# Performance work log

Measured on AMD Instinct MI355X. Metric: run time of the kernel, lower is better.

The kernel has to match this reference:

```python
import jax, jax.numpy as jnp
from jax import lax

D_MODEL = 2048
BATCH = 16
SEQ = 2048
DEPTH = 1
DEC_BATCH = 32
DEC_SEQ = 32
PAST_LEN = 4096

D_MIX = D_MODEL
D_ATTN = D_MIX // 2
D_LRU = D_MIX - D_ATTN
HEAD_DIM = 128
N_HEADS = D_ATTN // HEAD_DIM
N_LRU_BLOCKS = 8
LRU_BLOCK = D_LRU // N_LRU_BLOCKS
CONV_W = 4
LRU_C = 8.0
Q_BLOCK = 128
SPLITS = (D_ATTN, 2 * D_ATTN, 3 * D_ATTN, 3 * D_ATTN + N_HEADS,
          4 * D_ATTN + N_HEADS, 4 * D_ATTN + N_HEADS + D_LRU)
D_IN = 4 * D_ATTN + N_HEADS + 2 * D_LRU
ALPHA = (2.0 * DEPTH) ** 0.25
BETA = (8.0 * DEPTH) ** -0.25
LN_EPS = 1e-5
RMS_EPS = 1e-6


F32 = jnp.float32


def project(x, w_in, b_f):
    B, T, _ = x.shape
    z = jnp.einsum('btd,de->bte', x, w_in)
    o = SPLITS
    q = z[..., :o[0]].reshape(B, T, N_HEADS, HEAD_DIM)
    k = z[..., o[0]:o[1]].reshape(B, T, N_HEADS, HEAD_DIM)
    v = z[..., o[1]:o[2]].reshape(B, T, N_HEADS, HEAD_DIM)
    logf = jax.nn.log_sigmoid((z[..., o[2]:o[3]] + b_f).astype(F32))
    g_a = z[..., o[3]:o[4]]
    x_l = z[..., o[4]:o[5]]
    g_l = z[..., o[5]:]
    return q, k, v, logf, g_a, x_l, g_l


def fox_prompt(q, k, v, logf):
    B, S = q.shape[:2]
    scale = HEAD_DIM ** -0.5
    c = jnp.cumsum(logf, axis=1)
    cT = jnp.transpose(c, (0, 2, 1))
    nb = S // Q_BLOCK
    qb = jnp.transpose(q.reshape(B, nb, Q_BLOCK, N_HEADS, HEAD_DIM), (1, 0, 2, 3, 4))
    cb = jnp.transpose(c.reshape(B, nb, Q_BLOCK, N_HEADS), (1, 0, 3, 2))
    kpos = jnp.arange(S)

    def one_block(args):
        i, qi, ci = args
        s = jnp.einsum('bqhd,bkhd->bhqk', qi, k).astype(F32) * scale
        s = s + (ci[..., :, None] - cT[..., None, :])
        qpos = i * Q_BLOCK + jnp.arange(Q_BLOCK)
        mask = kpos[None, :] <= qpos[:, None]
        s = jnp.where(mask, s, -jnp.inf)
        p = jax.nn.softmax(s, axis=-1)
        return jnp.einsum('bhqk,bkhd->bqhd', p.astype(v.dtype), v)

    out = lax.map(one_block, (jnp.arange(nb), qb, cb))
    return jnp.transpose(out, (1, 0, 2, 3, 4)).reshape(B, S, N_HEADS, HEAD_DIM)


def fox_sample(q, k, v, logf, cache_k, cache_v, cache_logf):
    P = cache_k.shape[1]
    T = q.shape[1]
    scale = HEAD_DIM ** -0.5
    c_past = jnp.cumsum(cache_logf.astype(F32), axis=1)
    c_new = c_past[:, -1:, :] + jnp.cumsum(logf, axis=1)
    c_all = jnp.concatenate([c_past, c_new], axis=1)
    k_all = jnp.concatenate([cache_k, k.astype(cache_k.dtype)], axis=1)
    v_all = jnp.concatenate([cache_v, v.astype(cache_v.dtype)], axis=1)
    s = jnp.einsum('bqhd,bkhd->bhqk', q, k_all).astype(F32) * scale
    s = s + (jnp.transpose(c_new, (0, 2, 1))[..., :, None] - jnp.transpose(c_all, (0, 2, 1))[..., None, :])
    kpos = jnp.arange(P + T)
    qpos = P + jnp.arange(T)
    s = jnp.where(kpos[None, :] <= qpos[:, None], s, -jnp.inf)
    p = jax.nn.softmax(s, axis=-1)
    return jnp.einsum('bhqk,bkhd->bqhd', p.astype(v_all.dtype), v_all)


def rglru_branch(x_l, conv_hist, h0, reset_first, conv_w, conv_b, w_r, b_r, w_i, b_i, lru_lambda):
    B, T, _ = x_l.shape
    xpad = jnp.concatenate([conv_hist.astype(x_l.dtype), x_l], axis=1)
    xc = conv_b + xpad[:, 0:T] * conv_w[0]
    for j in range(1, CONV_W):
        xc = xc + xpad[:, j:j + T] * conv_w[j]
    new_hist = xpad[:, T:]
    xb = xc.reshape(B, T, N_LRU_BLOCKS, LRU_BLOCK)
    r = jax.nn.sigmoid((jnp.einsum('btnj,njk->btnk', xb, w_r).reshape(B, T, D_LRU) + b_r).astype(F32))
    i = jax.nn.sigmoid((jnp.einsum('btnj,njk->btnk', xb, w_i).reshape(B, T, D_LRU) + b_i).astype(F32))
    log_a = -LRU_C * r * jax.nn.softplus(-lru_lambda.astype(F32))
    a = jnp.exp(log_a)
    mult = jnp.sqrt(-jnp.expm1(2.0 * log_a))
    if reset_first:
        mult = jnp.where((jnp.arange(T) == 0)[None, :, None], 1.0, mult)
    u = mult * i * xc.astype(F32)

    def step(h, au):
        a_t, u_t = au
        h = a_t * h + u_t
        return h, h

    h_T, hs = lax.scan(step, h0.astype(F32), (jnp.swapaxes(a, 0, 1), jnp.swapaxes(u, 0, 1)))
    return jnp.swapaxes(hs, 0, 1).astype(x_l.dtype), h_T, new_hist


def group_rms(y, g, n_groups):
    B, T, D = y.shape
    yg = y.astype(F32).reshape(B, T, n_groups, D // n_groups)
    yg = yg * lax.rsqrt(jnp.mean(jnp.square(yg), axis=-1, keepdims=True) + RMS_EPS)
    return yg.reshape(B, T, D) * g.astype(F32)


def mix_and_norm(x, attn, lru, g_a, g_l, g_attn, g_lru, w_out, ln_g, ln_b):
    B, T, _ = x.shape
    ya = group_rms(attn.reshape(B, T, D_ATTN), g_attn, N_HEADS) * jax.nn.silu(g_a.astype(F32))
    yl = group_rms(lru, g_lru, N_LRU_BLOCKS) * jax.nn.silu(g_l.astype(F32))
    ycat = jnp.concatenate([ya, yl], axis=-1).astype(x.dtype)
    out = jnp.einsum('bte,ed->btd', ycat, w_out)
    h = ALPHA * x.astype(F32) + out.astype(F32)
    mu = jnp.mean(h, axis=-1, keepdims=True)
    var = jnp.mean(jnp.square(h - mu), axis=-1, keepdims=True)
    return ((h - mu) * lax.rsqrt(var + LN_EPS) * ln_g + ln_b).astype(x.dtype)


def setup_inputs(seed: int = 0) -> dict:
    key = jax.random.key(seed)
    ks = jax.random.split(key, 22)
    nrm = jax.random.normal
    x_prompt = nrm(ks[0], (BATCH, SEQ, D_MODEL), F32)
    x_sample = nrm(ks[1], (DEC_BATCH, DEC_SEQ, D_MODEL), F32)
    cache_k = nrm(ks[2], (DEPTH, DEC_BATCH, PAST_LEN, N_HEADS, HEAD_DIM), F32)
    cache_v = nrm(ks[3], (DEPTH, DEC_BATCH, PAST_LEN, N_HEADS, HEAD_DIM), F32)
    head_bias = jnp.linspace(2.0, 7.0, N_HEADS, dtype=F32)
    cache_logf = jax.nn.log_sigmoid(nrm(ks[4], (DEPTH, DEC_BATCH, PAST_LEN, N_HEADS), F32) + head_bias)
    state_h = 0.5 * nrm(ks[5], (DEPTH, DEC_BATCH, D_LRU), F32)
    state_conv = nrm(ks[6], (DEPTH, DEC_BATCH, CONV_W - 1, D_LRU), F32)
    w_in = nrm(ks[7], (DEPTH, D_MODEL, D_IN), F32) * D_MODEL ** -0.5
    b_f = head_bias + 0.1 * nrm(ks[8], (DEPTH, N_HEADS), F32)
    conv_w = nrm(ks[9], (DEPTH, CONV_W, D_LRU), F32) * CONV_W ** -0.5
    conv_b = 0.01 * nrm(ks[10], (DEPTH, D_LRU), F32)
    w_r = nrm(ks[11], (DEPTH, N_LRU_BLOCKS, LRU_BLOCK, LRU_BLOCK), F32) * LRU_BLOCK ** -0.5
    b_r = 0.01 * nrm(ks[12], (DEPTH, D_LRU), F32)
    w_i = nrm(ks[13], (DEPTH, N_LRU_BLOCKS, LRU_BLOCK, LRU_BLOCK), F32) * LRU_BLOCK ** -0.5
    b_i = 0.01 * nrm(ks[14], (DEPTH, D_LRU), F32)
    a_target = jax.random.uniform(ks[15], (DEPTH, D_LRU), F32, minval=0.9, maxval=0.999)
    p = a_target ** (1.0 / LRU_C)
    lru_lambda = jnp.log(p) - jnp.log1p(-p)
    g_attn = 1.0 + 0.02 * nrm(ks[16], (DEPTH, D_ATTN), F32)
    g_lru = 1.0 + 0.02 * nrm(ks[17], (DEPTH, D_LRU), F32)
    w_out = nrm(ks[18], (DEPTH, D_MIX, D_MODEL), F32) * (D_MIX ** -0.5) * BETA
    ln_g = 1.0 + 0.02 * nrm(ks[19], (DEPTH, D_MODEL), F32)
    ln_b = 0.01 * nrm(ks[20], (DEPTH, D_MODEL), F32)
    return {'x_prompt': x_prompt, 'x_sample': x_sample, 'cache_k': cache_k, 'cache_v': cache_v,
            'cache_logf': cache_logf, 'state_h': state_h, 'state_conv': state_conv,
            'w_in': w_in, 'b_f': b_f, 'conv_w': conv_w, 'conv_b': conv_b, 'w_r': w_r, 'b_r': b_r,
            'w_i': w_i, 'b_i': b_i, 'lru_lambda': lru_lambda, 'g_attn': g_attn, 'g_lru': g_lru,
            'w_out': w_out, 'ln_g': ln_g, 'ln_b': ln_b}


def reference(x_prompt, x_sample, cache_k, cache_v, cache_logf, state_h, state_conv,
              w_in, b_f, conv_w, conv_b, w_r, b_r, w_i, b_i, lru_lambda,
              g_attn, g_lru, w_out, ln_g, ln_b):
    xp, xs = x_prompt, x_sample
    kp_l, vp_l, fp_l, hp_l, cp_l = [], [], [], [], []
    ks_l, vs_l, fs_l, hs_l, cs_l = [], [], [], [], []
    for l in range(DEPTH):
        lru_w = (conv_w[l], conv_b[l], w_r[l], b_r[l], w_i[l], b_i[l], lru_lambda[l])
        q, k, v, logf, g_a, x_l, g_l = project(xp, w_in[l], b_f[l])
        attn = fox_prompt(q, k, v, logf)
        hist0 = jnp.zeros((xp.shape[0], CONV_W - 1, D_LRU), xp.dtype)
        h0 = jnp.zeros((xp.shape[0], D_LRU), F32)
        lru, h_T, hist_T = rglru_branch(x_l, hist0, h0, True, *lru_w)
        kp_l.append(k); vp_l.append(v); fp_l.append(logf); hp_l.append(h_T); cp_l.append(hist_T)
        xp = mix_and_norm(xp, attn, lru, g_a, g_l, g_attn[l], g_lru[l], w_out[l], ln_g[l], ln_b[l])
        q, k, v, logf, g_a, x_l, g_l = project(xs, w_in[l], b_f[l])
        attn = fox_sample(q, k, v, logf, cache_k[l], cache_v[l], cache_logf[l])
        lru, h_T, hist_T = rglru_branch(x_l, state_conv[l], state_h[l], False, *lru_w)
        ks_l.append(k); vs_l.append(v); fs_l.append(logf); hs_l.append(h_T); cs_l.append(hist_T)
        xs = mix_and_norm(xs, attn, lru, g_a, g_l, g_attn[l], g_lru[l], w_out[l], ln_g[l], ln_b[l])
    k_prompt = jnp.stack(kp_l, 0)
    v_prompt = jnp.stack(vp_l, 0)
    logf_prompt = jnp.stack(fp_l, 0)
    h_prompt = jnp.stack(hp_l, 0)
    conv_prompt = jnp.stack(cp_l, 0)
    k_sample = jnp.stack(ks_l, 0)
    v_sample = jnp.stack(vs_l, 0)
    logf_sample = jnp.stack(fs_l, 0)
    h_sample = jnp.stack(hs_l, 0)
    conv_sample = jnp.stack(cs_l, 0)
    return (xp, xs, k_prompt, v_prompt, logf_prompt, h_prompt, conv_prompt,
            k_sample, v_sample, logf_sample, h_sample, conv_sample)
```

## Files before the change

kernel.hip:

```cpp
#include <hip/hip_runtime.h>
#include <hip/hip_bf16.h>
#include <cstdio>
#include <cstdint>

#ifndef MK_N_LAUNCHES
#define MK_N_LAUNCHES 1
#endif

namespace pg8 {
#define PG8_LAS __attribute__((address_space(3)))
typedef unsigned short bf16_t;
typedef short bf16x8 __attribute__((ext_vector_type(8)));
typedef float f32x4 __attribute__((ext_vector_type(4)));
typedef unsigned u32x4 __attribute__((ext_vector_type(4)));
constexpr int BM = 256, BK = 64, HALF = 128, HTB = HALF * BK * 2  , STAGE_BYTES = 8 * HTB, NXCD = 8, WGM = 8;

__host__ __device__ __forceinline__ int lds_byte(int r, int c) { const int st = (r >> 4) * 2 + (c >> 5), rr = r & 15, cc = c & 31, ob = rr * 64 + cc * 2; return st * 1024 + (ob ^ (((ob >> 9) & 1) << 5)); }
__host__ __device__ __forceinline__ void stage_rc(int b, int& R, int& C) { const int st = b / 1024, sb = b % 1024, swz = sb ^ (((sb >> 9) & 1) << 5); R = (st >> 1) * 16 + swz / 64; C = (st & 1) * 32 + (swz % 64) / 2; }
__host__ __device__ __forceinline__ int perm32(int rho) { const int n = rho >> 4, i = rho & 15; return 8 * (i >> 2) + 4 * n + (i & 3); }

struct Unit { int pm, pn; };
struct Gemm { const bf16_t* A; const bf16_t* Bt; int M, N, K; };

struct StaticOrder {
    int nM, nN, nwg, G, c;
    __host__ __device__ void init(int M, int N, int G_, int c_) { nM = M / BM; nN = N / BM; nwg = nM * nN; G = G_; c = c_; }
    __host__ __device__ bool next(int i, Unit& u) const {
        const long L = (long)i * G + c; if (L >= nwg) return false;
        int wgid = (int)L; { const int q = nwg / NXCD, r = nwg % NXCD, xcd = wgid % NXCD, off = wgid / NXCD; wgid = (xcd < r ? xcd * (q + 1) : r * (q + 1) + (xcd - r) * q) + off; }
        const int nig = WGM * nN, gid = wgid / nig, fm = gid * WGM, gsz = (nM - fm) < WGM ? (nM - fm) : WGM;
        u.pm = fm + ((wgid % nig) % gsz); u.pn = (wgid % nig) / gsz; return true;
    }
    __device__ __forceinline__ void a_ready(const Unit&) const {}
    __device__ __forceinline__ void done(const Unit&) const {}
};

__device__ __forceinline__ unsigned cvt_pk_bf16(float lo, float hi) { unsigned r; asm volatile("v_cvt_pk_bf16_f32 %0, %1, %2" : "=v"(r) : "v"(lo), "v"(hi)); return r; }
__device__ __forceinline__ float silu_f(float v) { return v * __builtin_amdgcn_rcpf(1.0f + __builtin_amdgcn_exp2f(-1.4426950408889634f * v)); }

struct EpiIn {
    static constexpr bool PERM = true, AFTER_DRAIN = false;
    bf16_t* act; size_t act_stride;
    float* kout_p; float* vout_p; float* kout_s; float* vout_s; float* conv_p; float* conv_s;
    __device__ __forceinline__ void operator()(const f32x4 (&acc)[2][2][4][2], const Unit& u, int wr, int wc, int fr, int fq) const {
        const int ty = u.pn >> 2, colt = (u.pn & 3) * BM;
        const int row0 = u.pm * BM + wr * 64 + fr, col0 = colt + wc * 32 + 8 * fq;
        const bool samp = u.pm >= 128; const int rofs = samp ? 32768 : 0;
        bf16_t* base = act + (size_t)ty * act_stride;
        float* fo = (ty == 1) ? (samp ? kout_s : kout_p) : ((ty == 2) ? (samp ? vout_s : vout_p) : nullptr);
        const bool do_silu = (ty == 3) || (ty == 5);
#pragma unroll
        for (int ai = 0; ai < 2; ++ai)
#pragma unroll
            for (int m = 0; m < 4; ++m) { const int row = row0 + ai * HALF + m * 16; bf16_t* rowp = base + (size_t)row * 1024 + col0;
#pragma unroll
                for (int bj = 0; bj < 2; ++bj) { f32x4 v0 = acc[ai][bj][m][0], v1 = acc[ai][bj][m][1];
                    if (fo) { float* fp = fo + (size_t)(row - rofs) * 1024 + col0 + bj * HALF; *(f32x4*)fp = v0; *(f32x4*)(fp + 4) = v1; }
                    if (ty == 4) {
                        const int rl = row - rofs; const int t = samp ? (rl & 31) : (rl & 2047); const int tl = samp ? 29 : 2045;
                        if (t >= tl) { float* cp = (samp ? conv_s + (size_t)((rl >> 5) * 3 + (t - tl)) * 1024 : conv_p + (size_t)((rl >> 11) * 3 + (t - tl)) * 1024) + col0 + bj * HALF;
                            *(f32x4*)cp = v0; *(f32x4*)(cp + 4) = v1; }
                    }
                    if (do_silu) { v0[0] = silu_f(v0[0]); v0[1] = silu_f(v0[1]); v0[2] = silu_f(v0[2]); v0[3] = silu_f(v0[3]); v1[0] = silu_f(v1[0]); v1[1] = silu_f(v1[1]); v1[2] = silu_f(v1[2]); v1[3] = silu_f(v1[3]); }
                    u32x4 w; w.x = cvt_pk_bf16(v0[0], v0[1]); w.y = cvt_pk_bf16(v0[2], v0[3]); w.z = cvt_pk_bf16(v1[0], v1[1]); w.w = cvt_pk_bf16(v1[2], v1[3]);
                    *(u32x4*)(rowp + bj * HALF) = w; } }
    }
};
struct EpiRes {
    static constexpr bool PERM = false, AFTER_DRAIN = false;
    const float* xp; const float* xs; float* y; float alpha;
    __device__ __forceinline__ void operator()(const f32x4 (&acc)[2][2][4][2], const Unit& u, int wr, int wc, int fr, int fq) const {
        const int row0 = u.pm * BM + wr * 64 + fr, col0 = u.pn * BM + wc * 32 + 4 * fq;
        const bool samp = u.pm >= 128; const float* xb = samp ? xs - (size_t)0 : xp; const int rofs = samp ? 32768 : 0;
#pragma unroll
        for (int ai = 0; ai < 2; ++ai)
#pragma unroll
            for (int m = 0; m < 4; ++m) { const int row = row0 + ai * HALF + m * 16; const float* xr = xb + (size_t)(row - rofs) * 2048 + col0; float* yr = y + (size_t)row * 2048 + col0;
#pragma unroll
                for (int bj = 0; bj < 2; ++bj)
#pragma unroll
                    for (int n = 0; n < 2; ++n) { const f32x4 xv = *(const f32x4*)(xr + bj * HALF + n * 16); *(f32x4*)(yr + bj * HALF + n * 16) = xv * alpha + acc[ai][bj][m][n]; } }
    }
};
template <class Epi, class Sched, bool ALIGN_EPI = false, bool SP2 = false>
__device__ __forceinline__ void gemm_phase(PG8_LAS unsigned char* lds, const Gemm g, const Sched& S, const Epi& E) {
    const int tid = threadIdx.x, wid = __builtin_amdgcn_readfirstlane(tid >> 6), lane = tid & 63, wr = wid >> 2, wc = wid & 3, fr = lane & 15, fq = lane >> 4;
    const int K = g.K, nt = K / BK;
    unsigned voffA[2], voffB[2];
#pragma unroll
    for (int i = 0; i < 2; ++i) { int R, C; stage_rc(tid * 16 + i * 8192, R, C); const int Rb = Epi::PERM ? ((R & ~31) + perm32(R & 31)) : R;
        voffA[i] = (unsigned)(R * K + C) * 2u; voffB[i] = (unsigned)(Rb * K + C) * 2u; }
    const size_t kstep = (size_t)(BK * 2);
    const size_t hstep = (size_t)HALF * K * 2;
    const size_t tstep = 2 * hstep;
    const unsigned ldsw = (unsigned)wid * 1024u;
    const int aoff = lds_byte(wr * 64 + fr, fq * 8), boff = lds_byte(wc * 32 + fr, fq * 8);
#define PG8_SA(b, h) (((b) * 2 + (h)) * HTB)
#define PG8_SB(b, h) ((4 + (b) * 2 + (h)) * HTB)
#define PG8_STAGE(bufoff, gbase, voff) do { _Pragma("unroll") for (int _i = 0; _i < 2; ++_i) \
        __builtin_amdgcn_global_load_lds((const unsigned*)((const char*)(gbase) + (voff)[_i]), (PG8_LAS unsigned*)(lds + (bufoff) + ldsw + _i * 8192), 16, 0, 0); } while (0)
#define PG8_LDA(dst, b, h) do { _Pragma("unroll") for (int m = 0; m < 4; ++m) _Pragma("unroll") for (int k = 0; k < 2; ++k) dst[m][k] = *(const PG8_LAS bf16x8*)(lds + PG8_SA(b, h) + aoff + m * 2048 + k * 1024); } while (0)
#define PG8_LDB(dst, b, h) do { _Pragma("unroll") for (int n = 0; n < 2; ++n) _Pragma("unroll") for (int k = 0; k < 2; ++k) dst[n][k] = *(const PG8_LAS bf16x8*)(lds + PG8_SB(b, h) + boff + n * 2048 + k * 1024); } while (0)
#define PG8_MMA(ai, bj, At, Bt) do { __builtin_amdgcn_s_setprio(1); _Pragma("unroll") for (int m = 0; m < 4; ++m) _Pragma("unroll") for (int n = 0; n < 2; ++n) _Pragma("unroll") for (int k = 0; k < 2; ++k) \
        acc[ai][bj][m][n] = __builtin_amdgcn_mfma_f32_16x16x32_bf16(Bt[n][k], At[m][k], acc[ai][bj][m][n], 0, 0, 0); __builtin_amdgcn_s_setprio(0); } while (0)
#define PG8_WAIT_V(n) asm volatile("s_waitcnt vmcnt(" #n ")" ::: "memory")
#define PG8_WAIT_L(n) asm volatile("s_waitcnt lgkmcnt(" #n ")" ::: "memory")
#define PG8_BAR __builtin_amdgcn_s_barrier()
#define PG8_SCHED __builtin_amdgcn_sched_barrier(0)
    Unit cur, nxt; int ui = 0;
    if (!S.next(0, cur)) return;
    f32x4 acc[2][2][4][2];
#pragma unroll
    for (int a = 0; a < 2; ++a)
#pragma unroll
        for (int b = 0; b < 2; ++b)
#pragma unroll
            for (int m = 0; m < 4; ++m)
#pragma unroll
                for (int n = 0; n < 2; ++n) acc[a][b][m][n] = (f32x4){0.f, 0.f, 0.f, 0.f};
    bf16x8 At[4][2], B0[2][2], B1[2][2];
    const char* cA = (const char*)g.A + (size_t)cur.pm * tstep; const char* cB = (const char*)g.Bt + (size_t)cur.pn * tstep;
    S.a_ready(cur);
    if constexpr (SP2) {
        PG8_STAGE(PG8_SB(0, 0), cB, voffB); PG8_STAGE(PG8_SB(0, 1), cB + hstep, voffB); PG8_STAGE(PG8_SA(0, 0), cA, voffA); PG8_STAGE(PG8_SA(0, 1), cA + hstep, voffA);
        if (wr == 1) PG8_BAR;
        PG8_WAIT_V(2); PG8_BAR;
        PG8_STAGE(PG8_SB(1, 0), cB + kstep, voffB); PG8_STAGE(PG8_SA(1, 0), cA + kstep, voffA); PG8_STAGE(PG8_SB(1, 1), cB + hstep + kstep, voffB);
        PG8_WAIT_V(6); PG8_BAR;
    } else {
        PG8_STAGE(PG8_SB(0, 0), cB, voffB); PG8_STAGE(PG8_SA(0, 0), cA, voffA); PG8_STAGE(PG8_SB(0, 1), cB + hstep, voffB); PG8_STAGE(PG8_SA(0, 1), cA + hstep, voffA);
        if (wr == 1) PG8_BAR;
        PG8_WAIT_V(4); PG8_BAR;
        PG8_STAGE(PG8_SB(1, 0), cB + kstep, voffB); PG8_STAGE(PG8_SA(1, 0), cA + kstep, voffA); PG8_STAGE(PG8_SB(1, 1), cB + hstep + kstep, voffB);
        PG8_WAIT_V(6); PG8_BAR;
// ... 236 lines not shown
    float rs[16];
#pragma unroll
    for (int r = 0; r < 16; ++r) { const float rl = __builtin_amdgcn_rcpf(li_l[crow(r, hi)]); float s = 0.f;
#pragma unroll
        for (int d0 = 0; d0 < 4; ++d0) { o[d0][r] *= rl; s = fmaf(o[d0][r], o[d0][r], s); }
        s += __shfl_xor(s, 1); s += __shfl_xor(s, 2); s += __shfl_xor(s, 4); s += __shfl_xor(s, 8); s += __shfl_xor(s, 16);
        rs[r] = __builtin_amdgcn_rsqf(s * (1.0f / 128.0f) + 1e-6f); }
    float gw[4];
#pragma unroll
    for (int d0 = 0; d0 < 4; ++d0) gw[d0] = cur.gattn[d0 * 32 + r32];
#pragma unroll
    for (int rh = 0; rh < 2; ++rh) {
        unsigned short gq[8][4];
#pragma unroll
        for (int r8 = 0; r8 < 8; ++r8) { const int orow = wid * QBLK + crow(rh * 8 + r8, hi);
#pragma unroll
            for (int d0 = 0; d0 < 4; ++d0) gq[r8][d0] = *(const unsigned short*)(cur.GA + (size_t)orow * LDR + d0 * 32 + r32); }
#pragma unroll
        for (int r8 = 0; r8 < 8; ++r8) { const int r = rh * 8 + r8, orow = wid * QBLK + crow(r, hi);
#pragma unroll
            for (int d0 = 0; d0 < 4; ++d0) { const float ga = __uint_as_float((unsigned)gq[r8][d0] << 16);
                const float v = o[d0][r] * rs[r] * gw[d0] * ga; const float vn = __shfl_xor(v, 1);
                if ((r32 & 1) == 0) *(unsigned*)(cur.Y + (size_t)orow * LDY + d0 * 32 + r32) = cvtpk(v, vn); } }
        asm volatile("" ::: "memory"); }
    __syncthreads();
#undef RESC
#undef KBASE
#undef MASKT
#undef SEAM_K0
#undef HALF_STEP
}
#undef ROW
#undef VMW
#undef VMWN
#undef SLOAD_H
#undef SWRITE_HK
#undef SWRITE_HV
#undef SWRITE_H

struct SwaItem { int bh, qb0, qb1; };
__device__ __forceinline__ SwaItem swa_decode(int L, int nbh, int nqb, int nx) {
    SwaItem it; int x;
    { const int xcd = L & 7, k = L >> 3, gi = k / nx, r = k - gi * nx; it.bh = gi * 8 + xcd; x = r; }
    it.qb0 = x; it.qb1 = nqb - 1 - x;
    return it;
}
struct PTensors { const bf16* Q; const bf16* K; const bf16* V; const float* Bias; const bf16* GA; bf16* Y; const float* gattn; };
__device__ __forceinline__ BlockRef swa_ref(const SwaItem& it, int pass, const PTensors& T) {
    const int qb = pass ? it.qb1 : it.qb0, b = it.bh >> 3, h = it.bh & 7; const size_t row0 = (size_t)b * 2048 + (size_t)qb * QB;
    BlockRef r; r.Q = T.Q + row0 * LDR + h * D; r.K = T.K + (size_t)b * 2048 * LDR + h * D; r.V = T.V + (size_t)b * 2048 * LDR + h * D;
    r.Bias = T.Bias + (size_t)it.bh * 2048; r.GA = T.GA + row0 * LDR + h * D; r.Y = T.Y + row0 * LDY + h * D; r.gattn = T.gattn + h * D; r.P0 = qb * QB;
    return r;
}
__device__ __forceinline__ void attn_prompt_phase(char* lds, const PTensors& T, int wg, int nwg) {
    constexpr int nqb = 8, nx = 4, nbh = 128, total = nx * nbh;
    int L = wg; if (L >= total) return;
    SwaItem it = swa_decode(L, nbh, nqb, nx); int pass = 0;
    BlockRef cur = swa_ref(it, 0, T);
    Seam S;
    causal_prime(cur, lds, S);
    int par = 0;
    for (;;) {
        const bool more_pass = pass == 0 && it.qb1 != it.qb0, more_item = L + nwg < total, last = !more_pass && !more_item;
        SwaItem itn = it; int passn = pass + 1, Ln = L;
        if (!more_pass) { passn = 0; Ln = more_item ? L + nwg : L; itn = swa_decode(Ln, nbh, nqb, nx); }
        const BlockRef nxt = last ? cur : swa_ref(itn, passn, T);
        causal_block(cur, nxt, lds, S, par);
        if (last) break;
        cur = nxt; it = itn; pass = passn; L = Ln; par ^= 1;
    }
}
}

namespace sa {
using namespace pa;
constexpr int SA_BIAS = 131072, SA_WS = SA_BIAS + 4160 * 4, SA_M = SA_WS + 2048, SA_L = SA_M + 1024, SA_WT = SA_L + 1024, LDS_BYTES = SA_WT + 64;
constexpr float SQRTD = 11.313708498984761f, C2 = 1.4426950408889634f * SCALE;
struct STensors { const bf16* Q; const bf16* Kn; const bf16* Vn; const float* ck; const float* cv; const float* clogf; const float* logf_s; const bf16* GA; bf16* Y; const float* gattn; };

__device__ __forceinline__ void sm_step(f32x16& p, float& m_reg, float& l_reg, float& alpha, bf16x8& pa0, bf16x8& pa1) {
    float pmax = p[0];
#pragma unroll
    for (int r = 1; r < 16; ++r) pmax = fmaxf(pmax, p[r]);
    { auto rr = __builtin_amdgcn_permlane32_swap(__float_as_uint(pmax), __float_as_uint(pmax), false, false);
      pmax = fmaxf(__uint_as_float(rr[0]), __uint_as_float(rr[1])); }
    float mn;
    if (__builtin_expect(__all((pmax - m_reg) * SCALE <= THR), 1)) { mn = m_reg; alpha = 1.f; }
    else { mn = fmaxf(m_reg, pmax); alpha = __builtin_amdgcn_exp2f((m_reg - mn) * C2); m_reg = mn; }
    const float mnL = -mn * C2;
    float ps = 0.f;
#pragma unroll
    for (int r = 0; r < 16; ++r) { p[r] = __builtin_amdgcn_exp2f(fmaf(p[r], C2, mnL)); ps += p[r]; }
    { auto rr = __builtin_amdgcn_permlane32_swap(__float_as_uint(ps), __float_as_uint(ps), false, false);
      ps = __uint_as_float(rr[0]) + __uint_as_float(rr[1]); }
    l_reg = l_reg * alpha + ps;
#define PK4(P, B_, OUT) do { unsigned a0 = cvtpk(P[B_+0], P[B_+1]), a1 = cvtpk(P[B_+2], P[B_+3]);                          \
        unsigned b0 = cvtpk(P[B_+4], P[B_+5]), b1 = cvtpk(P[B_+6], P[B_+7]);                                             \
        auto r0 = __builtin_amdgcn_permlane32_swap(a0, b0, false, false); auto r1 = __builtin_amdgcn_permlane32_swap(a1, b1, false, false); \
        u32x4 w = {r0[0], r1[0], r0[1], r1[1]}; OUT = *reinterpret_cast<bf16x8*>(&w); } while (0)
    PK4(p, 0, pa0); PK4(p, 8, pa1);
#undef PK4
}

__device__ __forceinline__ void sample_unit(char* lds, int b, int h, const STensors& T) {
    const int tid = threadIdx.x, wid = __builtin_amdgcn_readfirstlane(tid >> 6); int lane = tid & 63; asm volatile("" : "+v"(lane));
    const int r32 = lane & 31, hi = lane >> 5;
    char* Kt = lds + wid * 16384; char* Vt = Kt + 8192;
    float* biasL = (float*)(lds + SA_BIAS);
    float* ws = (float*)(lds + SA_WS) + wid * 64; float* li_l = ws; float* al_l = ws + 32;
    float* Mx = (float*)(lds + SA_M); float* Lx = (float*)(lds + SA_L); float* wt = (float*)(lds + SA_WT);
    {
        const float* lf = T.clogf + ((size_t)b * 4096 + 512 * wid + 8 * lane) * 8 + h;
        float v[8], e[8];
#pragma unroll
        for (int k = 0; k < 8; ++k) v[k] = lf[k * 8];
        float run = 0.f;
#pragma unroll
        for (int k = 7; k >= 0; --k) { e[k] = run; run += v[k]; }
        float incl = run;
#pragma unroll
        for (int off = 1; off < 64; off <<= 1) { const float t = __shfl_down(incl, off); if (lane + off < 64) incl += t; }
        const float excl = incl - run;
        if (lane == 0) wt[wid] = incl;
// ... 264 lines not shown
__device__ __forceinline__ void prompt_unit(char* lds, const LTensors& T, int b, int n) {
    const int tid = threadIdx.x, wid = __builtin_amdgcn_readfirstlane(tid >> 6); const int lane0 = tid & 63;
    load_weights(lds, T, n);
    __syncthreads();
    float* XA = (float*)(lds + L_XA); float* XU = (float*)(lds + L_XU); float* CAR = (float*)(lds + L_CAR);
#pragma unroll 1
    for (int ch = 0; ch < 8; ++ch) {
        int lane = lane0; asm volatile("" : "+v"(lane)); const int r32 = lane & 31, hi = lane >> 5;
        const int t0 = ch * 256 + wid * 32; const size_t row = (size_t)b * 2048 + t0;
        bf16x8 af[8];
        tile_afrags<false>(lds, T.XL + row * 1024 + n * 128, t0, nullptr, af, r32, hi);
        f32x16 H[4];
#pragma unroll
        for (int cb = 0; cb < 4; ++cb) { const int par = cb & 1, c = cb * 32 + r32;
            f32x16 PA, PU; float tA, tU;
            cb_maps(lds, af, cb, t0 == 0, PA, PU, tA, tU, r32, hi);
            if (hi == 0) { XA[(par * 8 + wid) * 32 + r32] = tA; XU[(par * 8 + wid) * 32 + r32] = tU; }
            __syncthreads();
            float hin = CAR[(ch & 1) * 128 + c];
            for (int w2 = 0; w2 < wid; ++w2) hin = fmaf(XA[(par * 8 + w2) * 32 + r32], hin, XU[(par * 8 + w2) * 32 + r32]);
#pragma unroll
            for (int r = 0; r < 16; ++r) H[cb][r] = fmaf(PA[r], hin, PU[r]);
            if (wid == 7 && hi == 1) { CAR[((ch + 1) & 1) * 128 + c] = H[cb][15]; if (ch == 7) T.h_p[(size_t)b * 1024 + n * 128 + c] = H[cb][15]; } }
        { int r32v = r32, hiv = hi; asm volatile("" : "+v"(r32v), "+v"(hiv)); tile_out(lds, H, T.GL + row * 1024 + n * 128, T.Y + row * 2048 + 1024 + n * 128, r32v, hiv); }
    }
    __syncthreads();
}
__device__ __forceinline__ void sample_unit(char* lds, const LTensors& T, int n) {
    const int tid = threadIdx.x, wid = __builtin_amdgcn_readfirstlane(tid >> 6); const int lane0 = tid & 63;
    load_weights(lds, T, n);
    __syncthreads();
#pragma unroll 1
    for (int bi = 0; bi < 4; ++bi) { const int b = wid + 8 * bi;
        int lane = lane0; asm volatile("" : "+v"(lane)); const int r32 = lane & 31, hi = lane >> 5; const size_t row = 32768 + (size_t)b * 32;
        bf16x8 af[8];
        tile_afrags<true>(lds, T.XL + row * 1024 + n * 128, 0, T.state_conv + (size_t)b * 3 * 1024 + n * 128, af, r32, hi);
        f32x16 H[4];
#pragma unroll
        for (int cb = 0; cb < 4; ++cb) { const int c = n * 128 + cb * 32 + r32;
            f32x16 PA, PU; float tA, tU;
            cb_maps(lds, af, cb, false, PA, PU, tA, tU, r32, hi);
            const float hin = T.state_h[(size_t)b * 1024 + c];
#pragma unroll
            for (int r = 0; r < 16; ++r) H[cb][r] = fmaf(PA[r], hin, PU[r]);
            if (hi == 1) T.h_s[(size_t)b * 1024 + c] = H[cb][15]; }
        { int r32v = r32, hiv = hi; asm volatile("" : "+v"(r32v), "+v"(hiv)); tile_out(lds, H, T.GL + row * 1024 + n * 128, T.Y + row * 2048 + 1024 + n * 128, r32v, hiv); }
    }
    __syncthreads();
}
}

constexpr int NWAVES = 8;
constexpr int N_LAUNCHES = MK_N_LAUNCHES;
constexpr int PER_PHASE = 6;
constexpr int DM = 2048, SEQ = 2048, NB = 16, DB = 32, DS = 32, PAST = 4096, NH = 8, HD = 128, DA = 1024, DL = 1024;
constexpr int MP = NB * SEQ, MS = DB * DS, M = MP + MS;
constexpr int D_IN = 6152, NIN = 6144;
constexpr float LN_EPS = 1e-5f, ALPHA = 1.189207115002721f;
constexpr size_t O_YP = 0, O_YS = O_YP + (size_t)MP * DM, O_KP = O_YS + (size_t)MS * DM, O_VP = O_KP + (size_t)MP * DA, O_FP = O_VP + (size_t)MP * DA,
                 O_HP = O_FP + (size_t)MP * NH, O_CP = O_HP + (size_t)NB * DL, O_KS = O_CP + (size_t)NB * 3 * DL, O_VS = O_KS + (size_t)MS * DA, O_FS = O_VS + (size_t)MS * DA,
                 O_HS = O_FS + (size_t)MS * NH, O_CS = O_HS + (size_t)DB * DL, O_END = O_CS + (size_t)DB * 3 * DL;
static_assert(O_END == 138878976, "d_out size");
constexpr size_t MiB = 1u << 20;
constexpr size_t WS_CTL = 0, CTL_ZERO_BYTES = 1 * MiB;
constexpr size_t WS_WIN = 2 * MiB;
constexpr size_t WS_WOUT = 26 * MiB;
constexpr size_t WS_WR = 34 * MiB, WS_WI = 34 * MiB + 512 * 1024;
constexpr size_t WS_BIAS = 35 * MiB;
constexpr size_t WS_XB = 40 * MiB;
constexpr size_t ACT_BYTES = (size_t)M * 1024 * 2;
constexpr size_t WS_ACT = 172 * MiB;
constexpr size_t WS_YC = WS_ACT + 6 * ACT_BYTES;
constexpr size_t WS_END = WS_YC + (size_t)M * 2048 * 2;
static_assert(ACT_BYTES == 66 * MiB && WS_XB + (size_t)M * 2048 * 2 <= WS_ACT, "ws map");
constexpr int CW_TMO = 0, CW_CODE = 1, CW_BAR = 4096;
constexpr int PH_BYTES = 153600;
constexpr int LDSCTL_OFF = PH_BYTES, MISC_OFF = LDSCTL_OFF + 320, LDS_BYTES = 155648;
static_assert(MISC_OFF + 128 <= LDS_BYTES && sa::LDS_BYTES <= PH_BYTES && lru::LDS_BYTES <= PH_BYTES && pa::LDS_BYTES <= PH_BYTES && pg8::STAGE_BYTES <= PH_BYTES, "LDS map");

#define GAS __attribute__((address_space(1)))
#define LAS __attribute__((address_space(3)))
typedef unsigned short bf16;
typedef unsigned v4u __attribute__((ext_vector_type(4)));
typedef float f32x4 __attribute__((ext_vector_type(4)));
typedef GAS unsigned gu32;
#define RLX_AGENT __ATOMIC_RELAXED, __HIP_MEMORY_SCOPE_AGENT
#define LDS_WAIT() asm volatile("s_waitcnt lgkmcnt(0)" ::: "memory")
#define VM_WAIT() asm volatile("s_waitcnt vmcnt(0)" ::: "memory")
__device__ __forceinline__ unsigned f2bf(float f) { unsigned u = __builtin_bit_cast(unsigned, f); return (u + 0x7fffu + ((u >> 16) & 1u)) >> 16; }
__device__ __forceinline__ unsigned pk2(float lo, float hi) { return f2bf(lo) | (f2bf(hi) << 16); }

#define XB_TMO      128
#define XB_XCNT(j)  (256  + 64 * (j))
#define XB_XSUB(j)  (1280 + 64 * (j))
#define XB_XGEN(j)  (2304 + 64 * (j))
#define XB_TOP      3328
#define XB_TOPGEN   3392
#define XCD_BAR_WORDS 3456
#define XB_SPIN_CAP (1u << 18)

__device__ __forceinline__ unsigned xb_ld(unsigned* p)              { return __hip_atomic_load(p, __ATOMIC_RELAXED, __HIP_MEMORY_SCOPE_AGENT); }
__device__ __forceinline__ unsigned xb_add(unsigned* p, unsigned v) { return __hip_atomic_fetch_add(p, v, __ATOMIC_RELAXED, __HIP_MEMORY_SCOPE_AGENT); }
__device__ __forceinline__ unsigned xb_xcc_id() { return (unsigned)__builtin_amdgcn_s_getreg((3 << 11) | 20) & 0xFu; }
#define XB_SPIN(cond, bar) do { unsigned _sp = 0; while (cond) { __builtin_amdgcn_s_sleep(1); \
    if ((++_sp & 255u) == 0u) { if (xb_ld(&(bar)[XB_TMO])) break; if (_sp > XB_SPIN_CAP) { atomicAdd(&(bar)[XB_TMO], 1u); break; } } } } while (0)

struct XcdBarrier {
    unsigned* bar; unsigned x;
    volatile LAS unsigned* st;
};

__device__ __forceinline__ XcdBarrier xcd_barrier_post(unsigned* bar, volatile LAS unsigned* st) {
    XcdBarrier b; b.bar = bar; b.x = xb_xcc_id(); b.st = st;
    if (threadIdx.x == 0) (void)xb_add(&bar[XB_XCNT(b.x)], 1u);
    return b;
}
__device__ __forceinline__ void xcd_barrier_complete(unsigned* bar, unsigned x, unsigned& nloc, unsigned& nx) {
    const unsigned G = gridDim.x * gridDim.y * gridDim.z;
    unsigned sum, cnt, mine, sp = 0u;
    for (;;) {
        sum = 0u; cnt = 0u; mine = 0u;
#pragma unroll
        for (unsigned j = 0; j < 16; ++j) { const unsigned c = xb_ld(&bar[XB_XCNT(j)]); sum += c; cnt += (c > 0u) ? 1u : 0u; mine = (j == x) ? c : mine; }
        if (sum == G) break;
        __builtin_amdgcn_s_sleep(1);
        if ((++sp & 255u) == 0u) { if (xb_ld(&bar[XB_TMO])) break; if (sp > XB_SPIN_CAP) { atomicAdd(&bar[XB_TMO], 1u); break; } }
    }
    nloc = mine > 0u ? mine : 1u; nx = cnt > 0u ? cnt : 1u;
// ... 29 lines not shown
}

__device__ __forceinline__ float wave_sum(float v) {
#pragma unroll
    for (int o = 1; o < 64; o <<= 1) v += __shfl_xor(v, o);
    return v;
}
__device__ __forceinline__ void p0_transpose_item(const float* W, int ldw, int scol, bf16* WT, int K, int drow, int k0, LAS float* scr, int lane) {
#pragma unroll 8
    for (int i = 0; i < 32; ++i) { const int kk = 2 * i + (lane >> 5); scr[kk * 33 + (lane & 31)] = W[(size_t)(k0 + kk) * ldw + scol + (lane & 31)]; }
    LDS_WAIT(); asm volatile("" ::: "memory");
    const int c = lane & 7;
#pragma unroll
    for (int j = 0; j < 4; ++j) { const int n = (lane >> 3) + 8 * j; const LAS float* s = scr + (8 * c) * 33 + n;
        v4u o; o.x = pk2(s[0 * 33], s[1 * 33]); o.y = pk2(s[2 * 33], s[3 * 33]); o.z = pk2(s[4 * 33], s[5 * 33]); o.w = pk2(s[6 * 33], s[7 * 33]);
        *(GAS v4u*)(WT + (size_t)(drow + n) * K + k0 + 8 * c) = o; }
    LDS_WAIT(); asm volatile("" ::: "memory");
}

struct Args { const float* in[21]; float* out; unsigned char* ws; int ph_lo, ph_hi; };

__global__ void __launch_bounds__(NWAVES * 64, 2) fwd_kernel(Args args) {
    extern __shared__ __attribute__((aligned(16))) unsigned char lds[];
    LAS unsigned char* ldsl = (LAS unsigned char*)lds;
    volatile LAS unsigned* MISC = (volatile LAS unsigned*)(ldsl + MISC_OFF);
    const int tid = threadIdx.x, lane = tid & 63, wave = __builtin_amdgcn_readfirstlane(tid >> 6);
    const int G = gridDim.x, bx = blockIdx.x;
    unsigned char* ws = args.ws;
    gu32* ctl = (gu32*)(ws + WS_CTL);
    float* out = args.out;
    const float* x_p = args.in[0]; const float* x_s = args.in[1];
    bf16* WinT = (bf16*)(ws + WS_WIN); bf16* WoutT = (bf16*)(ws + WS_WOUT); bf16* WrT = (bf16*)(ws + WS_WR); bf16* WiT = (bf16*)(ws + WS_WI);
    float* BIAS = (float*)(ws + WS_BIAS); bf16* XB = (bf16*)(ws + WS_XB); bf16* ACT = (bf16*)(ws + WS_ACT); bf16* YC = (bf16*)(ws + WS_YC);
    constexpr size_t ACT_EL = ACT_BYTES / 2;
    bf16* QB = ACT; bf16* KBf = ACT + ACT_EL; bf16* VBf = ACT + 2 * ACT_EL; bf16* GA = ACT + 3 * ACT_EL; bf16* XL = ACT + 4 * ACT_EL; bf16* GL = ACT + 5 * ACT_EL;

    for (int u = tid; u < (LDS_BYTES - LDSCTL_OFF) / 4; u += NWAVES * 64) ((LAS unsigned*)(ldsl + LDSCTL_OFF))[u] = 0u;
    __syncthreads();
    XcdBarrier bar; bar.bar = (unsigned*)(ctl + CW_BAR); bar.x = 0; bar.st = nullptr;
    if (N_LAUNCHES != PER_PHASE) bar = xcd_barrier_post((unsigned*)(ctl + CW_BAR), MISC + 8);
#define GRID_BAR(seam) do { if (N_LAUNCHES == PER_PHASE) { if (tid == 0) __hip_atomic_store(ctl + CW_TMO, 0xBADBA0u | (unsigned)(seam), RLX_AGENT); } else { xcd_barrier(bar); } } while (0)
    const int lo = args.ph_lo, hi_ph = args.ph_hi;
#ifndef ONLY_PHASE
#define ONLY_PHASE -1
#endif
#define IN(k) (lo <= (k) && (k) < hi_ph && (ONLY_PHASE < 0 || ONLY_PHASE == (k)))
#define BOTH(k) (IN(k) && IN((k) + 1))
#ifndef PROBE_REPEAT
#define PROBE_REPEAT -1
#endif
#define REP(k) for (int rep_ = 0; rep_ < ((PROBE_REPEAT == (k)) ? 2 : 1); ++rep_)

    if (IN(0)) {
        const int gw = bx * NWAVES + wave, NGW = G * NWAVES;
        const float* w_in = args.in[7]; const float* w_out = args.in[18]; const float* w_r = args.in[11]; const float* w_i = args.in[13]; const float* b_f = args.in[8];
        LAS float* scr = (LAS float*)(ldsl + wave * 16384);
        constexpr int I_IN = 32 * 192, I_OUT = 32 * 64, I_R = 64, NITEMS = I_IN + I_OUT + 2 * I_R;
        for (int it = gw; it < NITEMS; it += NGW) {
            int r = it;
            if (r < I_IN) { const int kb = r / 192, nb = r % 192; p0_transpose_item(w_in, D_IN, 32 * nb + (nb >= 96 ? 8 : 0), WinT, 2048, 32 * nb, 64 * kb, scr, lane); continue; } r -= I_IN;
            if (r < I_OUT) { const int kb = r / 64, nb = r % 64; p0_transpose_item(w_out, 2048, 32 * nb, WoutT, 2048, 32 * nb, 64 * kb, scr, lane); continue; } r -= I_OUT;
            if (r < I_R) { const int n = r >> 3, kb = (r >> 2) & 1, nb = r & 3; p0_transpose_item(w_r + (size_t)n * 16384, 128, 32 * nb, WrT + (size_t)n * 16384, 128, 32 * nb, 64 * kb, scr, lane); continue; } r -= I_R;
            { const int n = r >> 3, kb = (r >> 2) & 1, nb = r & 3; p0_transpose_item(w_i + (size_t)n * 16384, 128, 32 * nb, WiT + (size_t)n * 16384, 128, 32 * nb, 64 * kb, scr, lane); }
        }
        __syncthreads();
        LAS float* wf = (LAS float*)ldsl;
#pragma unroll
        for (int i = 0; i < 4; ++i) { const int k = tid + 512 * i; const f32x4 a = *(const f32x4*)(w_in + (size_t)k * D_IN + 3072), b = *(const f32x4*)(w_in + (size_t)k * D_IN + 3076);
            wf[0 * 2048 + k] = a[0]; wf[1 * 2048 + k] = a[1]; wf[2 * 2048 + k] = a[2]; wf[3 * 2048 + k] = a[3]; wf[4 * 2048 + k] = b[0]; wf[5 * 2048 + k] = b[1]; wf[6 * 2048 + k] = b[2]; wf[7 * 2048 + k] = b[3]; }
        __syncthreads();
        const float bfl = (lane < 8) ? b_f[lane] : 0.f;
        for (int m = gw; m < M; m += NGW) {
            const float* xr = (m < MP) ? x_p + (size_t)m * DM : x_s + (size_t)(m - MP) * DM;
            f32x4 v[8];
#pragma unroll
            for (int j = 0; j < 8; ++j) v[j] = *(const f32x4*)(xr + 4 * lane + 256 * j);
            GAS unsigned long long* o8 = (GAS unsigned long long*)(XB + (size_t)m * DM) + lane;
#pragma unroll
            for (int j = 0; j < 8; ++j) o8[64 * j] = (unsigned long long)pk2(v[j][0], v[j][1]) | ((unsigned long long)pk2(v[j][2], v[j][3]) << 32);
            float acc[8];
#pragma unroll
            for (int h = 0; h < 8; ++h) { float a = 0.f;
#pragma unroll
                for (int j = 0; j < 8; ++j) { const f32x4 w = *(const LAS f32x4*)(wf + h * 2048 + 256 * j + 4 * lane); a = fmaf(v[j][0], w[0], a); a = fmaf(v[j][1], w[1], a); a = fmaf(v[j][2], w[2], a); a = fmaf(v[j][3], w[3], a); }
                acc[h] = wave_sum(a); asm volatile("" ::: "memory"); }
            float z = acc[0];
#pragma unroll
            for (int h = 1; h < 8; ++h) z = (lane == h) ? acc[h] : z;
            if (lane < 8) { z += bfl; const float lf = fminf(z, 0.f) - log1pf(expf(-fabsf(z)));
                float* fo = (m < MP) ? out + O_FP + (size_t)m * NH : out + O_FS + (size_t)(m - MP) * NH; fo[lane] = lf; }
        }
        if (BOTH(0)) GRID_BAR(0);
    }

    if (IN(1)) {
        REP(1) {
        pg8::Gemm g{XB, WinT, M, NIN, DM}; pg8::StaticOrder S; S.init(M, NIN, G, bx);
        pg8::EpiIn E{ACT, ACT_EL, out + O_KP, out + O_VP, out + O_KS, out + O_VS, out + O_CP, out + O_CS};
        pg8::gemm_phase<pg8::EpiIn, pg8::StaticOrder, true, true>(ldsl, g, S, E);
        }
        if (BOTH(1)) GRID_BAR(1);
    }

    if (IN(2)) {
        {
            const int gwr = (G - 1 - bx) * NWAVES + wave;
            for (int bh = gwr; bh < NB * NH; bh += G * NWAVES) { const int b = bh >> 3, h = bh & 7;
                const float* lf = out + O_FP + ((size_t)b * SEQ + 32 * lane) * NH + h;
                float v[32];
#pragma unroll
                for (int k = 0; k < 32; ++k) v[k] = lf[k * NH];
#pragma unroll
                for (int k = 1; k < 32; ++k) v[k] += v[k - 1];
                float incl = v[31];
#pragma unroll
                for (int off = 1; off < 64; off <<= 1) { const float t = __shfl_up(incl, off); if (lane >= off) incl += t; }
                const float excl = incl - v[31];
                float* bo = BIAS + (size_t)bh * SEQ + 32 * lane;
#pragma unroll
                for (int k = 0; k < 32; k += 4) *(f32x4*)(bo + k) = (f32x4){-(v[k] + excl) * sa::SQRTD, -(v[k + 1] + excl) * sa::SQRTD, -(v[k + 2] + excl) * sa::SQRTD, -(v[k + 3] + excl) * sa::SQRTD};
            }
        }
        lru::LTensors LT{(const pa::bf16*)XL, (const pa::bf16*)GL, (pa::bf16*)YC, (const pa::bf16*)WrT, (const pa::bf16*)WiT, args.in[9], args.in[10], args.in[12], args.in[14], args.in[15], args.in[17],
                         args.in[5], args.in[6], out + O_HP, out + O_HS};
#if defined(NO_LS)
        for (int u = bx; u < 128; u += G) lru::prompt_unit((char*)lds, LT, u >> 3, u & 7);
#elif defined(NO_LP)
        for (int u = bx; u < 8; u += G) lru::sample_unit((char*)lds, LT, u);
#else
        REP(2) for (int u = bx; u < 136; u += G) { if (u < 128) lru::prompt_unit((char*)lds, LT, u >> 3, u & 7); else lru::sample_unit((char*)lds, LT, u - 128); }
#endif
        if (BOTH(2)) GRID_BAR(2);
    }

    if (IN(3)) {
        const pa::PTensors PT{(const pa::bf16*)QB, (const pa::bf16*)KBf, (const pa::bf16*)VBf, BIAS, (const pa::bf16*)GA, (pa::bf16*)YC, args.in[16]};
#ifndef NO_PA
        REP(30) pa::attn_prompt_phase((char*)lds, PT, bx, G);
#endif
        const sa::STensors ST{(const pa::bf16*)(QB + (size_t)MP * 1024), (const pa::bf16*)(KBf + (size_t)MP * 1024), (const pa::bf16*)(VBf + (size_t)MP * 1024), args.in[2], args.in[3], args.in[4],
                              out + O_FS, (const pa::bf16*)(GA + (size_t)MP * 1024), (pa::bf16*)(YC + (size_t)MP * 2048), args.in[16]};
#ifndef NO_SA
        REP(31) for (int u = bx; u < DB * NH; u += G) sa::sample_unit((char*)lds, u >> 3, u & 7, ST);
#endif
        if (BOTH(3)) GRID_BAR(3);
    }

    if (IN(4)) {
        REP(4) {
        pg8::Gemm g{YC, WoutT, M, DM, DM}; pg8::StaticOrder S; S.init(M, DM, G, bx);
        pg8::EpiRes E{x_p, x_s, out + O_YP, ALPHA};
        pg8::gemm_phase<pg8::EpiRes, pg8::StaticOrder, true, true>(ldsl, g, S, E);
        }
        if (BOTH(4)) GRID_BAR(4);
    }

    if (IN(5)) {
        const int gw = bx * NWAVES + wave, NGW = G * NWAVES;
        const float* ln_g = args.in[19]; const float* ln_b = args.in[20];
        f32x4 gv[8], bv[8];
#pragma unroll
        for (int j = 0; j < 8; ++j) { gv[j] = *(const f32x4*)(ln_g + 4 * lane + 256 * j); bv[j] = *(const f32x4*)(ln_b + 4 * lane + 256 * j); }
        for (int m = gw; m < M; m += NGW) {
            float* yr = out + O_YP + (size_t)m * DM + 4 * lane;
            f32x4 v[8]; float s = 0.f;
#pragma unroll
            for (int j = 0; j < 8; ++j) { v[j] = *(const f32x4*)(yr + 256 * j); s += (v[j][0] + v[j][1]) + (v[j][2] + v[j][3]); }
            const float mean = wave_sum(s) * (1.f / DM); float s2 = 0.f;
#pragma unroll
            for (int j = 0; j < 8; ++j) { v[j] = v[j] - mean; s2 += (v[j][0] * v[j][0] + v[j][1] * v[j][1]) + (v[j][2] * v[j][2] + v[j][3] * v[j][3]); }
            const float rstd = 1.f / sqrtf(wave_sum(s2) * (1.f / DM) + LN_EPS);
#pragma unroll
            for (int j = 0; j < 8; ++j) *(f32x4*)(yr + 256 * j) = v[j] * rstd * gv[j] + bv[j];
        }
    }
#undef IN
#undef BOTH
#undef GRID_BAR
}

extern "C" void kernel_launch(void* const* d_in, const int* in_sizes, int n_in, void* d_out, int out_size, void* d_ws, size_t ws_size, hipStream_t stream) {
    static int grid = 0;
    if (grid == 0) {
        if (n_in != 21 || (size_t)out_size != O_END || ws_size < WS_END) { fprintf(stderr, "kernel_launch: unexpected shapes: n_in %d out %d ws %zu (need >= %zu); nothing launched\n", n_in, out_size, ws_size, (size_t)WS_END); grid = -1; return; }
        int dev = 0, cus = 0, per_cu = 0;
        if (hipGetDevice(&dev) != hipSuccess || hipDeviceGetAttribute(&cus, hipDeviceAttributeMultiprocessorCount, dev) != hipSuccess) { fprintf(stderr, "kernel_launch: device query failed\n"); grid = -1; return; }
        if (hipFuncSetAttribute((const void*)fwd_kernel, hipFuncAttributeMaxDynamicSharedMemorySize, LDS_BYTES) != hipSuccess) { fprintf(stderr, "kernel_launch: hipFuncSetAttribute failed\n"); grid = -1; return; }
        if (hipOccupancyMaxActiveBlocksPerMultiprocessor(&per_cu, (const void*)fwd_kernel, NWAVES * 64, LDS_BYTES) != hipSuccess || per_cu < 1)
            fprintf(stderr, "kernel_launch: note: occupancy query reports %d workgroups per CU\n", per_cu);
        (void)hipGetLastError();
        grid = cus;
    }
    if (grid < 0) return;
    if (hipMemsetAsync((char*)d_ws + WS_CTL, 0, CTL_ZERO_BYTES, stream) != hipSuccess) { fprintf(stderr, "kernel_launch: memset failed\n"); return; }
    Args a{};
    for (int i = 0; i < 21; ++i) a.in[i] = (const float*)d_in[i];
    a.out = (float*)d_out; a.ws = (unsigned char*)d_ws;
    if (N_LAUNCHES == 1) { a.ph_lo = 0; a.ph_hi = PER_PHASE; hipLaunchKernelGGL(fwd_kernel, dim3(grid), dim3(NWAVES * 64), LDS_BYTES, stream, a); }
    else { for (int li = 0; li < PER_PHASE; ++li) { a.ph_lo = li; a.ph_hi = li + 1; hipLaunchKernelGGL(fwd_kernel, dim3(grid), dim3(NWAVES * 64), LDS_BYTES, stream, a); } }
    const hipError_t le = hipPeekAtLastError();
    if (le != hipSuccess) fprintf(stderr, "kernel_launch: launch failed: %s\n", hipGetErrorName(le));
}
```

Measured before the change: 1.920 ms.

## Merge LRU, prompt and sample attention into one atomic work-queue phase

Folds the LRU, prompt-attention and sample-attention phases into one phase that hands out items through global atomic counters, removing two grid barriers and balancing load across workgroups. The forget-gate bias prefix scan moves into the input-GEMM phase, running on workgroups left idle by the tile schedule. The output GEMM now writes bf16 through a permuted epilogue, and the residual alpha*x add moves into the LayerNorm pass, so the fp32 residual read-modify-write leaves the GEMM epilogue. Risks: atomic contention and counter reset across launches, the lost cross-item prefetch seam in prompt attention, and bf16 rounding of the projection output before the residual add.

```diff
diff --git a/kernel.hip b/kernel.hip
--- a/kernel.hip
+++ b/kernel.hip
@@ -66,20 +66,19 @@
                     *(u32x4*)(rowp + bj * HALF) = w; } }
     }
 };
-struct EpiRes {
-    static constexpr bool PERM = false, AFTER_DRAIN = false;
-    const float* xp; const float* xs; float* y; float alpha;
+struct EpiOut {
+    static constexpr bool PERM = true, AFTER_DRAIN = false;
+    bf16_t* O;
     __device__ __forceinline__ void operator()(const f32x4 (&acc)[2][2][4][2], const Unit& u, int wr, int wc, int fr, int fq) const {
-        const int row0 = u.pm * BM + wr * 64 + fr, col0 = u.pn * BM + wc * 32 + 4 * fq;
-        const bool samp = u.pm >= 128; const float* xb = samp ? xs - (size_t)0 : xp; const int rofs = samp ? 32768 : 0;
+        const int row0 = u.pm * BM + wr * 64 + fr, col0 = u.pn * BM + wc * 32 + 8 * fq;
 #pragma unroll
         for (int ai = 0; ai < 2; ++ai)
 #pragma unroll
-            for (int m = 0; m < 4; ++m) { const int row = row0 + ai * HALF + m * 16; const float* xr = xb + (size_t)(row - rofs) * 2048 + col0; float* yr = y + (size_t)row * 2048 + col0;
-#pragma unroll
-                for (int bj = 0; bj < 2; ++bj)
-#pragma unroll
-                    for (int n = 0; n < 2; ++n) { const f32x4 xv = *(const f32x4*)(xr + bj * HALF + n * 16); *(f32x4*)(yr + bj * HALF + n * 16) = xv * alpha + acc[ai][bj][m][n]; } }
+            for (int m = 0; m < 4; ++m) { bf16_t* rowp = O + (size_t)(row0 + ai * HALF + m * 16) * 2048 + col0;
+#pragma unroll
+                for (int bj = 0; bj < 2; ++bj) { const f32x4 v0 = acc[ai][bj][m][0], v1 = acc[ai][bj][m][1];
+                    u32x4 w; w.x = cvt_pk_bf16(v0[0], v0[1]); w.y = cvt_pk_bf16(v0[2], v0[3]); w.z = cvt_pk_bf16(v1[0], v1[1]); w.w = cvt_pk_bf16(v1[2], v1[3]);
+                    *(u32x4*)(rowp + bj * HALF) = w; } }
     }
 };
 template <class Epi, class Sched, bool ALIGN_EPI = false, bool SP2 = false>
@@ -422,23 +421,16 @@
     r.Bias = T.Bias + (size_t)it.bh * 2048; r.GA = T.GA + row0 * LDR + h * D; r.Y = T.Y + row0 * LDY + h * D; r.gattn = T.gattn + h * D; r.P0 = qb * QB;
     return r;
 }
-__device__ __forceinline__ void attn_prompt_phase(char* lds, const PTensors& T, int wg, int nwg) {
-    constexpr int nqb = 8, nx = 4, nbh = 128, total = nx * nbh;
-    int L = wg; if (L >= total) return;
-    SwaItem it = swa_decode(L, nbh, nqb, nx); int pass = 0;
-    BlockRef cur = swa_ref(it, 0, T);
+__device__ __forceinline__ void prompt_item(char* lds, const PTensors& T, int L) {
+    constexpr int nqb = 8, nx = 4, nbh = 128;
+    const SwaItem it = swa_decode(L, nbh, nqb, nx);
+    const BlockRef b1 = swa_ref(it, 1, T);
+    BlockRef cur = swa_ref(it, 0, T), nxt = b1;
     Seam S;
     causal_prime(cur, lds, S);
     int par = 0;
-    for (;;) {
-        const bool more_pass = pass == 0 && it.qb1 != it.qb0, more_item = L + nwg < total, last = !more_pass && !more_item;
-        SwaItem itn = it; int passn = pass + 1, Ln = L;
-        if (!more_pass) { passn = 0; Ln = more_item ? L + nwg : L; itn = swa_decode(Ln, nbh, nqb, nx); }
-        const BlockRef nxt = last ? cur : swa_ref(itn, passn, T);
-        causal_block(cur, nxt, lds, S, par);
-        if (last) break;
-        cur = nxt; it = itn; pass = passn; L = Ln; par ^= 1;
-    }
+#pragma unroll 1
+    for (int p = 0; p < 2; ++p) { causal_block(cur, nxt, lds, S, par); cur = b1; nxt = b1; par ^= 1; }
 }
 }
 
@@ -809,7 +801,7 @@
 
 constexpr int NWAVES = 8;
 constexpr int N_LAUNCHES = MK_N_LAUNCHES;
-constexpr int PER_PHASE = 6;
+constexpr int PER_PHASE = 5;
 constexpr int DM = 2048, SEQ = 2048, NB = 16, DB = 32, DS = 32, PAST = 4096, NH = 8, HD = 128, DA = 1024, DL = 1024;
 constexpr int MP = NB * SEQ, MS = DB * DS, M = MP + MS;
 constexpr int D_IN = 6152, NIN = 6144;
@@ -830,7 +822,7 @@
 constexpr size_t WS_YC = WS_ACT + 6 * ACT_BYTES;
 constexpr size_t WS_END = WS_YC + (size_t)M * 2048 * 2;
 static_assert(ACT_BYTES == 66 * MiB && WS_XB + (size_t)M * 2048 * 2 <= WS_ACT, "ws map");
-constexpr int CW_TMO = 0, CW_CODE = 1, CW_BAR = 4096;
+constexpr int CW_TMO = 0, CW_CODE = 1, CW_BAR = 4096, CW_QUEUE = 8192;
 constexpr int PH_BYTES = 153600;
 constexpr int LDSCTL_OFF = PH_BYTES, MISC_OFF = LDSCTL_OFF + 320, LDS_BYTES = 155648;
 static_assert(MISC_OFF + 128 <= LDS_BYTES && sa::LDS_BYTES <= PH_BYTES && lru::LDS_BYTES <= PH_BYTES && pa::LDS_BYTES <= PH_BYTES && pg8::STAGE_BYTES <= PH_BYTES, "LDS map");
@@ -966,6 +958,7 @@
 #define REP(k) for (int rep_ = 0; rep_ < ((PROBE_REPEAT == (k)) ? 2 : 1); ++rep_)
 
     if (IN(0)) {
+        REP(0) {
         const int gw = bx * NWAVES + wave, NGW = G * NWAVES;
         const float* w_in = args.in[7]; const float* w_out = args.in[18]; const float* w_r = args.in[11]; const float* w_i = args.in[13]; const float* b_f = args.in[8];
         LAS float* scr = (LAS float*)(ldsl + wave * 16384);
@@ -1004,6 +997,8 @@
             if (lane < 8) { z += bfl; const float lf = fminf(z, 0.f) - log1pf(expf(-fabsf(z)));
                 float* fo = (m < MP) ? out + O_FP + (size_t)m * NH : out + O_FS + (size_t)(m - MP) * NH; fo[lane] = lf; }
         }
+        __syncthreads();
+        }
         if (BOTH(0)) GRID_BAR(0);
     }
 
@@ -1013,13 +1008,11 @@
         pg8::EpiIn E{ACT, ACT_EL, out + O_KP, out + O_VP, out + O_KS, out + O_VS, out + O_CP, out + O_CS};
         pg8::gemm_phase<pg8::EpiIn, pg8::StaticOrder, true, true>(ldsl, g, S, E);
         }
-        if (BOTH(1)) GRID_BAR(1);
-    }
-
-    if (IN(2)) {
         {
-            const int gwr = (G - 1 - bx) * NWAVES + wave;
-            for (int bh = gwr; bh < NB * NH; bh += G * NWAVES) { const int b = bh >> 3, h = bh & 7;
+            const int idle0 = ((M / 256) * (NIN / 256)) % G, nidle = G - idle0;
+            if (bx >= idle0) {
+            const int gwr = (bx - idle0) * NWAVES + wave;
+            for (int bh = gwr; bh < NB * NH; bh += nidle * NWAVES) { const int b = bh >> 3, h = bh & 7;
                 const float* lf = out + O_FP + ((size_t)b * SEQ + 32 * lane) * NH + h;
                 float v[32];
 #pragma unroll
@@ -1033,53 +1026,54 @@
                 float* bo = BIAS + (size_t)bh * SEQ + 32 * lane;
 #pragma unroll
                 for (int k = 0; k < 32; k += 4) *(f32x4*)(bo + k) = (f32x4){-(v[k] + excl) * sa::SQRTD, -(v[k + 1] + excl) * sa::SQRTD, -(v[k + 2] + excl) * sa::SQRTD, -(v[k + 3] + excl) * sa::SQRTD};
-            }
+            } }
         }
+        if (BOTH(1)) GRID_BAR(1);
+    }
+
+    if (IN(2)) {
         lru::LTensors LT{(const pa::bf16*)XL, (const pa::bf16*)GL, (pa::bf16*)YC, (const pa::bf16*)WrT, (const pa::bf16*)WiT, args.in[9], args.in[10], args.in[12], args.in[14], args.in[15], args.in[17],
                          args.in[5], args.in[6], out + O_HP, out + O_HS};
-#if defined(NO_LS)
-        for (int u = bx; u < 128; u += G) lru::prompt_unit((char*)lds, LT, u >> 3, u & 7);
-#elif defined(NO_LP)
-        for (int u = bx; u < 8; u += G) lru::sample_unit((char*)lds, LT, u);
-#else
-        REP(2) for (int u = bx; u < 136; u += G) { if (u < 128) lru::prompt_unit((char*)lds, LT, u >> 3, u & 7); else lru::sample_unit((char*)lds, LT, u - 128); }
-#endif
-        if (BOTH(2)) GRID_BAR(2);
-    }
-
-    if (IN(3)) {
         const pa::PTensors PT{(const pa::bf16*)QB, (const pa::bf16*)KBf, (const pa::bf16*)VBf, BIAS, (const pa::bf16*)GA, (pa::bf16*)YC, args.in[16]};
-#ifndef NO_PA
-        REP(30) pa::attn_prompt_phase((char*)lds, PT, bx, G);
-#endif
         const sa::STensors ST{(const pa::bf16*)(QB + (size_t)MP * 1024), (const pa::bf16*)(KBf + (size_t)MP * 1024), (const pa::bf16*)(VBf + (size_t)MP * 1024), args.in[2], args.in[3], args.in[4],
                               out + O_FS, (const pa::bf16*)(GA + (size_t)MP * 1024), (pa::bf16*)(YC + (size_t)MP * 2048), args.in[16]};
-#ifndef NO_SA
-        REP(31) for (int u = bx; u < DB * NH; u += G) sa::sample_unit((char*)lds, u >> 3, u & 7, ST);
-#endif
+        constexpr int N_LRU = 136, N_PA = 512, N_SA = 256;
+#define QUEUE_LOOP(qidx, nitems, BODY) do { gu32* qctr_ = ctl + CW_QUEUE + 64 * (qidx); \
+            for (int k_ = 0;; ++k_) { if (tid == 0) MISC[16 + (k_ & 1)] = __hip_atomic_fetch_add(qctr_, 1u, RLX_AGENT); __syncthreads(); \
+                const int item = (int)MISC[16 + (k_ & 1)]; if (item >= (nitems)) break; BODY; } __syncthreads(); } while (0)
+        REP(2) {
+        QUEUE_LOOP(3 * rep_ + 0, N_LRU, { if (item < 128) lru::prompt_unit((char*)lds, LT, item >> 3, item & 7); else lru::sample_unit((char*)lds, LT, item - 128); });
+        QUEUE_LOOP(3 * rep_ + 1, N_PA, pa::prompt_item((char*)lds, PT, item));
+        QUEUE_LOOP(3 * rep_ + 2, N_SA, sa::sample_unit((char*)lds, item >> 3, item & 7, ST));
+        }
+#undef QUEUE_LOOP
+        if (BOTH(2)) GRID_BAR(2);
+    }
+
+    if (IN(3)) {
+        REP(3) {
+        pg8::Gemm g{YC, WoutT, M, DM, DM}; pg8::StaticOrder S; S.init(M, DM, G, bx);
+        pg8::EpiOut E{XB};
+        pg8::gemm_phase<pg8::EpiOut, pg8::StaticOrder, true, true>(ldsl, g, S, E);
+        }
         if (BOTH(3)) GRID_BAR(3);
     }
 
     if (IN(4)) {
-        REP(4) {
-        pg8::Gemm g{YC, WoutT, M, DM, DM}; pg8::StaticOrder S; S.init(M, DM, G, bx);
-        pg8::EpiRes E{x_p, x_s, out + O_YP, ALPHA};
-        pg8::gemm_phase<pg8::EpiRes, pg8::StaticOrder, true, true>(ldsl, g, S, E);
-        }
-        if (BOTH(4)) GRID_BAR(4);
-    }
-
-    if (IN(5)) {
         const int gw = bx * NWAVES + wave, NGW = G * NWAVES;
         const float* ln_g = args.in[19]; const float* ln_b = args.in[20];
         f32x4 gv[8], bv[8];
 #pragma unroll
         for (int j = 0; j < 8; ++j) { gv[j] = *(const f32x4*)(ln_g + 4 * lane + 256 * j); bv[j] = *(const f32x4*)(ln_b + 4 * lane + 256 * j); }
         for (int m = gw; m < M; m += NGW) {
+            const float* xr = ((m < MP) ? x_p + (size_t)m * DM : x_s + (size_t)(m - MP) * DM) + 4 * lane;
+            const bf16* orow = XB + (size_t)m * DM + 4 * lane;
             float* yr = out + O_YP + (size_t)m * DM + 4 * lane;
             f32x4 v[8]; float s = 0.f;
 #pragma unroll
-            for (int j = 0; j < 8; ++j) { v[j] = *(const f32x4*)(yr + 256 * j); s += (v[j][0] + v[j][1]) + (v[j][2] + v[j][3]); }
+            for (int j = 0; j < 8; ++j) { const f32x4 xv = *(const f32x4*)(xr + 256 * j); const uint2 ob = *(const uint2*)(orow + 256 * j);
+                const f32x4 ov = {__uint_as_float(ob.x << 16), __uint_as_float(ob.x & 0xffff0000u), __uint_as_float(ob.y << 16), __uint_as_float(ob.y & 0xffff0000u)};
+                v[j] = xv * ALPHA + ov; s += (v[j][0] + v[j][1]) + (v[j][2] + v[j][3]); }
             const float mean = wave_sum(s) * (1.f / DM); float s2 = 0.f;
 #pragma unroll
             for (int j = 0; j < 8; ++j) { v[j] = v[j] - mean; s2 += (v[j][0] * v[j][0] + v[j][1] * v[j][1]) + (v[j][2] * v[j][2] + v[j][3] * v[j][3]); }
```

After: 1.754 ms. -8.6%, faster.
